# Performance work log

Measured on AMD Instinct MI355X. Metric: run time of the kernel, lower is better.

## Reference

```python
import jax, jax.numpy as jnp
from jax import lax

D_MODEL = 1024
BATCH = 32
SEQ = 2048
DEPTH = 1
DEC_BATCH = 128
DEC_SEQ = 8
PAST_LEN = 8192

POOL_WINDOWS = (2, 4, 8, 16)
N_POOL_GROUPS = len(POOL_WINDOWS)
POOL_WIDTH = D_MODEL // 2
POOL_GROUP_DIM = POOL_WIDTH // N_POOL_GROUPS
POOL_STATE = max(POOL_WINDOWS) - 1
ATTN_PATTERNS = ((128, 1), (512, 4), (2048, 16))
N_ATTN_GROUPS = len(ATTN_PATTERNS)
HEAD_DIM = 64
HEADS_PER_GROUP = 4
N_HEADS = N_ATTN_GROUPS * HEADS_PER_GROUP
QKV_WIDTH = N_HEADS * HEAD_DIM
ATTN_OUT_WIDTH = HEADS_PER_GROUP * HEAD_DIM
GATE_WIDTH = D_MODEL
IN_SPLITS = (POOL_WIDTH, POOL_WIDTH + QKV_WIDTH, POOL_WIDTH + 2 * QKV_WIDTH,
             POOL_WIDTH + 3 * QKV_WIDTH, POOL_WIDTH + 3 * QKV_WIDTH + GATE_WIDTH)
IN_WIDTH = POOL_WIDTH + 3 * QKV_WIDTH + 2 * GATE_WIDTH
D_FF = 4 * D_MODEL
QBLOCK = 128
EPS = 1e-6
F32 = jnp.float32


def rms_norm(x, w):
    x32 = x.astype(F32)
    y = x32 * lax.rsqrt(jnp.mean(jnp.square(x32), axis=-1, keepdims=True) + EPS)
    return y.astype(x.dtype) * w


def project(x, ln1, w_in, q_norm, k_norm):
    B, T, _ = x.shape
    p = jnp.einsum('btd,de->bte', rms_norm(x, ln1), w_in)
    a, q, k, v, g_a, g_b = jnp.split(p, IN_SPLITS, axis=-1)
    heads = lambda t: t.reshape(B, T, N_HEADS, HEAD_DIM)
    return a, rms_norm(heads(q), q_norm), rms_norm(heads(k), k_norm), heads(v), g_a, g_b


def causal_multiscale_pool(a, prev, pos0, lin, scale):
    B, T, _ = a.shape
    P = prev.shape[1]
    full = jnp.concatenate([prev, a], axis=1).astype(F32)
    cs = jnp.concatenate([jnp.zeros((B, 1, POOL_WIDTH), F32), lax.cumsum(full, axis=1)], axis=1)
    end = cs[:, P + 1:]
    pos = pos0 + jnp.arange(T)
    means = []
    for g, w in enumerate(POOL_WINDOWS):
        cg = slice(g * POOL_GROUP_DIM, (g + 1) * POOL_GROUP_DIM)
        start = cs[:, P + 1 - w:P + 1 - w + T, cg]
        cnt = jnp.minimum(pos + 1, w).astype(F32)[None, :, None]
        means.append((end[..., cg] - start) / cnt)
    diff = (jnp.concatenate(means, axis=-1) - a.astype(F32)).astype(a.dtype)
    z = jnp.einsum('btgc,gce->btge', diff.reshape(B, T, N_POOL_GROUPS, POOL_GROUP_DIM), lin)
    return z.reshape(B, T, POOL_WIDTH) * scale


def masked_softmax_stats(s, valid):
    s = jnp.where(valid, s, -jnp.inf)
    m = jnp.max(s, axis=-1, keepdims=True)
    p = jnp.exp(s - m)
    den = jnp.sum(p, axis=-1, keepdims=True)
    return p / den, (m + jnp.log(den))[..., 0]


def dilated_attention_prompt(q, k, v, dil, band):
    B, S, H, Dh = q.shape
    L = S // dil
    nb = -(-L // QBLOCK)
    Lp = nb * QBLOCK
    BD = B * dil

    def by_residue(x):
        x = x.reshape(B, L, dil, H, Dh).transpose(0, 2, 1, 3, 4).reshape(BD, L, H, Dh)
        return jnp.pad(x, ((0, 0), (0, Lp - L), (0, 0), (0, 0))).astype(F32)

    qr, kr, vr = by_residue(q), by_residue(k), by_residue(v)

    def band_rows(x):
        xp = jnp.pad(x, ((0, 0), (QBLOCK, 0), (0, 0), (0, 0)))
        prev = xp[:, :Lp].reshape(BD, nb, QBLOCK, H, Dh)
        cur = x.reshape(BD, nb, QBLOCK, H, Dh)
        return jnp.concatenate([prev, cur], axis=2)

    qb = qr.reshape(BD, nb, QBLOCK, H, Dh)
    kb, vb = band_rows(kr), band_rows(vr)
    s = jnp.einsum('bnqhd,bnkhd->bnhqk', qb, kb) * (HEAD_DIM ** -0.5)
    qi = jnp.arange(QBLOCK)[:, None]
    kj = jnp.arange(2 * QBLOCK)[None, :]
    dist = qi + QBLOCK - kj
    key_pos = jnp.arange(nb)[:, None, None] * QBLOCK - QBLOCK + kj[None]
    valid = (dist >= 0) & (dist <= band) & (key_pos >= 0)
    p, lse = masked_softmax_stats(s, valid[None, :, None])
    o = jnp.einsum('bnhqk,bnkhd->bnqhd', p, vb).reshape(BD, Lp, H, Dh)[:, :L]
    o = o.reshape(B, dil, L, H, Dh).transpose(0, 2, 1, 3, 4).reshape(B, S, H, Dh)
    lse = lse.transpose(0, 1, 3, 2).reshape(BD, Lp, H)[:, :L]
    lse = lse.reshape(B, dil, L, H).transpose(0, 2, 1, 3).reshape(B, S, H)
    return o, lse


def dilated_attention_sample(q, k_full, v_full, dil, band):
    B, T, H, Dh = q.shape
    Lw = k_full.shape[1] - T
    idx = Lw + jnp.arange(T)[:, None] - jnp.arange(band + 1)[None, :] * dil
    valid = idx >= 0
    idxc = jnp.maximum(idx, 0)
    kg = k_full[:, idxc].astype(F32)
    vg = v_full[:, idxc].astype(F32)
    s = jnp.einsum('bthd,btjhd->bthj', q.astype(F32), kg) * (HEAD_DIM ** -0.5)
    p, lse = masked_softmax_stats(s, valid[None, :, None, :])
    return jnp.einsum('bthj,btjhd->bthd', p, vg), lse


def combine_groups(outs, lses, dtype):
    wts = jax.nn.softmax(jnp.stack(lses, axis=0), axis=0)
    o = jnp.einsum('gbth,gbthd->bthd', wts, jnp.stack(outs, axis=0))
    B, T = o.shape[:2]
    return o.reshape(B, T, ATTN_OUT_WIDTH).astype(dtype)


def merge_and_mlp(x, a_mix, attn, g_a, g_b, w_pa, w_pb, w_o, ln2, w_up, w_down):
    branch_a = jnp.einsum('btc,cd->btd', a_mix, w_pa)
    branch_b = jnp.einsum('btc,cd->btd', attn, w_pb)
    mixed = jax.nn.sigmoid(g_a) * branch_a + jax.nn.sigmoid(g_b) * branch_b
    h = x + jnp.einsum('btd,de->bte', mixed, w_o)
    z = jnp.einsum('btd,df->btf', rms_norm(h, ln2), w_up)
    return h + jnp.einsum('btf,fd->btd', jnp.square(jax.nn.relu(z)), w_down)


def setup_inputs(seed: int = 0) -> dict:
    key = jax.random.key(seed)
    ks = jax.random.split(key, 20)
    nrm = lambda k, shape, sc: jax.random.normal(k, shape, F32) * sc
    return {
        'x_prompt': nrm(ks[0], (BATCH, SEQ, D_MODEL), 1.0),
        'x_sample': nrm(ks[1], (DEC_BATCH, DEC_SEQ, D_MODEL), 1.0),
        'state_pool': nrm(ks[2], (DEPTH, DEC_BATCH, POOL_STATE, POOL_WIDTH), 1.0),
        'cache_kv1': nrm(ks[3], (DEPTH, DEC_BATCH, min(ATTN_PATTERNS[0][0], PAST_LEN), 2, HEADS_PER_GROUP, HEAD_DIM), 1.0),
        'cache_kv2': nrm(ks[4], (DEPTH, DEC_BATCH, min(ATTN_PATTERNS[1][0], PAST_LEN), 2, HEADS_PER_GROUP, HEAD_DIM), 1.0),
        'cache_kv3': nrm(ks[5], (DEPTH, DEC_BATCH, min(ATTN_PATTERNS[2][0], PAST_LEN), 2, HEADS_PER_GROUP, HEAD_DIM), 1.0),
        'ln1': 1.0 + nrm(ks[6], (DEPTH, D_MODEL), 0.02),
        'w_in': nrm(ks[7], (DEPTH, D_MODEL, IN_WIDTH), D_MODEL ** -0.5),
        'q_norm': 1.0 + nrm(ks[8], (DEPTH, N_HEADS, HEAD_DIM), 0.02),
        'k_norm': 1.0 + nrm(ks[9], (DEPTH, N_HEADS, HEAD_DIM), 0.02),
        'pool_lin': nrm(ks[10], (DEPTH, N_POOL_GROUPS, POOL_GROUP_DIM, POOL_GROUP_DIM), POOL_GROUP_DIM ** -0.5),
        'pool_scale': 1.0 + nrm(ks[11], (DEPTH, POOL_WIDTH), 0.02),
        'w_pa': nrm(ks[12], (DEPTH, POOL_WIDTH, D_MODEL), POOL_WIDTH ** -0.5),
        'w_pb': nrm(ks[13], (DEPTH, ATTN_OUT_WIDTH, D_MODEL), ATTN_OUT_WIDTH ** -0.5),
        'w_o': nrm(ks[14], (DEPTH, D_MODEL, D_MODEL), D_MODEL ** -0.5),
        'ln2': 1.0 + nrm(ks[15], (DEPTH, D_MODEL), 0.02),
        'w_up': nrm(ks[16], (DEPTH, D_MODEL, D_FF), D_MODEL ** -0.5),
        'w_down': nrm(ks[17], (DEPTH, D_FF, D_MODEL), D_FF ** -0.5),
    }


def reference(x_prompt, x_sample, state_pool, cache_kv1, cache_kv2, cache_kv3, ln1, w_in, q_norm, k_norm,
              pool_lin, pool_scale, w_pa, w_pb, w_o, ln2, w_up, w_down):
    caches = (cache_kv1, cache_kv2, cache_kv3)
    yp, ys = x_prompt, x_sample
    pool_p, pool_s = [], []
    kv_p = [[] for _ in ATTN_PATTERNS]
    kv_s = [[] for _ in ATTN_PATTERNS]
    for l in range(DEPTH):
        a, q, k, v, g_a, g_b = project(yp, ln1[l], w_in[l], q_norm[l], k_norm[l])
        B, S = a.shape[:2]
        a_mix = causal_multiscale_pool(a, jnp.zeros((B, POOL_STATE, POOL_WIDTH), a.dtype), 0,
                                       pool_lin[l], pool_scale[l])
        pool_p.append(a[:, S - POOL_STATE:])
        outs, lses = [], []
        for g, (win, dil) in enumerate(ATTN_PATTERNS):
            hs = slice(g * HEADS_PER_GROUP, (g + 1) * HEADS_PER_GROUP)
            o, lse = dilated_attention_prompt(q[:, :, hs], k[:, :, hs], v[:, :, hs], dil, win // dil)
            outs.append(o)
            lses.append(lse)
            keep = min(win, S)
            kv_p[g].append(jnp.stack([k[:, S - keep:, hs], v[:, S - keep:, hs]], axis=2))
        yp = merge_and_mlp(yp, a_mix, combine_groups(outs, lses, yp.dtype), g_a, g_b,
                           w_pa[l], w_pb[l], w_o[l], ln2[l], w_up[l], w_down[l])

        a, q, k, v, g_a, g_b = project(ys, ln1[l], w_in[l], q_norm[l], k_norm[l])
        T = a.shape[1]
        a_mix = causal_multiscale_pool(a, state_pool[l], PAST_LEN, pool_lin[l], pool_scale[l])
        pool_s.append(jnp.concatenate([state_pool[l], a], axis=1)[:, T:])
        outs, lses = [], []
        for g, (win, dil) in enumerate(ATTN_PATTERNS):
            hs = slice(g * HEADS_PER_GROUP, (g + 1) * HEADS_PER_GROUP)
            buf = caches[g][l]
            k_full = jnp.concatenate([buf[:, :, 0], k[:, :, hs]], axis=1)
            v_full = jnp.concatenate([buf[:, :, 1], v[:, :, hs]], axis=1)
            o, lse = dilated_attention_sample(q[:, :, hs], k_full, v_full, dil, win // dil)
            outs.append(o)
            lses.append(lse)
            kv_s[g].append(jnp.stack([k_full[:, T:], v_full[:, T:]], axis=2))
        ys = merge_and_mlp(ys, a_mix, combine_groups(outs, lses, ys.dtype), g_a, g_b,
                           w_pa[l], w_pb[l], w_o[l], ln2[l], w_up[l], w_down[l])

    pool_prompt = jnp.stack(pool_p)
    kv1_prompt = jnp.stack(kv_p[0])
    kv2_prompt = jnp.stack(kv_p[1])
    kv3_prompt = jnp.stack(kv_p[2])
    pool_sample = jnp.stack(pool_s)
    kv1_sample = jnp.stack(kv_s[0])
    kv2_sample = jnp.stack(kv_s[1])
    kv3_sample = jnp.stack(kv_s[2])
    return (yp, ys, pool_prompt, kv1_prompt, kv2_prompt, kv3_prompt, pool_sample, kv1_sample, kv2_sample, kv3_sample)
```

## Files before the change

kernel.hip:

```cpp
#include <hip/hip_runtime.h>
#include <hip/hip_cooperative_groups.h>
#include <cstdio>
#include <cstdint>
namespace cg = cooperative_groups;
namespace pg8 {
#define PG8_LAS __attribute__((address_space(3)))
typedef unsigned short bf16_t;
typedef short bf16x8 __attribute__((ext_vector_type(8)));
typedef float f32x4 __attribute__((ext_vector_type(4)));
typedef unsigned u32x4 __attribute__((ext_vector_type(4)));
constexpr int BM = 256, BK = 64, HALF = 128, HTB = HALF * BK * 2  , STAGE_BYTES = 8 * HTB, NXCD = 8, WGM = 8;

__host__ __device__ __forceinline__ int lds_byte(int r, int c) { const int st = (r >> 4) * 2 + (c >> 5), rr = r & 15, cc = c & 31, ob = rr * 64 + cc * 2; return st * 1024 + (ob ^ (((ob >> 9) & 1) << 5)); }
__host__ __device__ __forceinline__ void stage_rc(int b, int& R, int& C) { const int st = b / 1024, sb = b % 1024, swz = sb ^ (((sb >> 9) & 1) << 5); R = (st >> 1) * 16 + swz / 64; C = (st & 1) * 32 + (swz % 64) / 2; }
__host__ __device__ __forceinline__ int perm32(int rho) { const int n = rho >> 4, i = rho & 15; return 8 * (i >> 2) + 4 * n + (i & 3); }

struct Unit { int pm, pn; };
struct Gemm { const bf16_t* A; const bf16_t* Bt; int M, N, K; };

struct StaticOrder {
    int nM, nN, nwg, G, c;
    __host__ __device__ void init(int M, int N, int G_, int c_) { nM = M / BM; nN = N / BM; nwg = nM * nN; G = G_; c = c_; }
    __host__ __device__ bool next(int i, Unit& u) const {
        const long L = (long)i * G + c; if (L >= nwg) return false;
// ... 231 lines not shown
#pragma unroll
            for (int ai = 0; ai < 2; ++ai)
#pragma unroll
                for (int m = 0; m < 4; ++m) { const int row = rbase + ai * 128 + m * 16;
#pragma unroll
                    for (int bj = 0; bj < 2; ++bj) { f32x4 v0 = acc[ai][bj][m][0], v1 = acc[ai][bj][m][1];
#pragma unroll
                        for (int i = 0; i < 4; ++i) { v0[i] = __builtin_amdgcn_rcpf(1.0f + __expf(-v0[i])); v1[i] = __builtin_amdgcn_rcpf(1.0f + __expf(-v1[i])); }
                        *(u32x4*)(G + (size_t)row * 1024 + cb + bj * 128) = pack8(v0, v1); } }
        }
    }
};
template <bool FIRST> struct EpiGate {
    static constexpr bool PERM = true, AFTER_DRAIN = false;
    const bf16_t* G; bf16_t* O;
    __device__ __forceinline__ void operator()(const f32x4 (&acc)[2][2][4][2], const Unit& u, int wr, int wc, int fr, int fq) const {
        const int rbase = u.pm * 256 + wr * 64 + fr, cb = u.pn * 256 + wc * 32 + fq * 8;
#pragma unroll
        for (int ai = 0; ai < 2; ++ai)
#pragma unroll
            for (int m = 0; m < 4; ++m) { const size_t ro = (size_t)(rbase + ai * 128 + m * 16) * 1024 + cb;
#pragma unroll
                for (int bj = 0; bj < 2; ++bj) { f32x4 g0, g1; unpack8(*(const u32x4*)(G + ro + bj * 128), g0, g1);
                    f32x4 v0 = acc[ai][bj][m][0] * g0, v1 = acc[ai][bj][m][1] * g1;
                    if (!FIRST) { f32x4 o0, o1; unpack8(*(const u32x4*)(O + ro + bj * 128), o0, o1); v0 += o0; v1 += o1; }
                    *(u32x4*)(O + ro + bj * 128) = pack8(v0, v1); }
                asm volatile("" ::: "memory"); }
    }
};
struct EpiH {
    static constexpr bool PERM = true, AFTER_DRAIN = false;
    const float *xp, *xs, *ln2; float* y; bf16_t* HN; float* SSP;
    __device__ __forceinline__ void operator()(const f32x4 (&acc)[2][2][4][2], const Unit& u, int wr, int wc, int fr, int fq) const {
        const int rbase = u.pm * 256 + wr * 64 + fr, cb = u.pn * 256 + wc * 32 + fq * 8;
        f32x4 w[2][2];
#pragma unroll
        for (int bj = 0; bj < 2; ++bj) { w[bj][0] = *(const f32x4*)(ln2 + cb + bj * 128); w[bj][1] = *(const f32x4*)(ln2 + cb + bj * 128 + 4); }
#pragma unroll
        for (int ai = 0; ai < 2; ++ai)
#pragma unroll
            for (int m = 0; m < 4; ++m) { const int row = rbase + ai * 128 + m * 16; const float* xr = (row < MP ? xp + (size_t)row * 1024 : xs + (size_t)(row - MP) * 1024) + cb;
                float ss = 0.f;
#pragma unroll
                for (int bj = 0; bj < 2; ++bj) { const f32x4 h0 = *(const f32x4*)(xr + bj * 128) + acc[ai][bj][m][0], h1 = *(const f32x4*)(xr + bj * 128 + 4) + acc[ai][bj][m][1];
                    float* yp = y + (size_t)row * 1024 + cb + bj * 128; *(f32x4*)yp = h0; *(f32x4*)(yp + 4) = h1;
                    ss += dot4(h0, h0) + dot4(h1, h1);
                    *(u32x4*)(HN + (size_t)row * 1024 + cb + bj * 128) = pack8(h0 * w[bj][0], h1 * w[bj][1]); }
                ss += __shfl_xor(ss, 16); ss += __shfl_xor(ss, 32);
                if (fq == 0) SSP[(size_t)row * 16 + u.pn * 4 + wc] = ss;
                asm volatile("" ::: "memory"); }
    }
};
struct EpiUp {
    static constexpr bool PERM = true, AFTER_DRAIN = false;
    const float* SSP; bf16_t* Z;
    __device__ __forceinline__ void operator()(const f32x4 (&acc)[2][2][4][2], const Unit& u, int wr, int wc, int fr, int fq) const {
        const int rbase = u.pm * 256 + wr * 64 + fr, cb = u.pn * 256 + wc * 32 + fq * 8;
#pragma unroll
        for (int ai = 0; ai < 2; ++ai)
#pragma unroll
            for (int m = 0; m < 4; ++m) { const int row = rbase + ai * 128 + m * 16; const f32x4* sp = (const f32x4*)(SSP + (size_t)row * 16);
                const f32x4 s4 = (sp[0] + sp[1]) + (sp[2] + sp[3]); const float rstd = __builtin_amdgcn_rsqf(((s4[0] + s4[1]) + (s4[2] + s4[3])) * (1.0f / 1024.0f) + EPS);
#pragma unroll
                for (int bj = 0; bj < 2; ++bj) { f32x4 v0 = acc[ai][bj][m][0] * rstd, v1 = acc[ai][bj][m][1] * rstd;
#pragma unroll
                    for (int i = 0; i < 4; ++i) { const float a = fmaxf(v0[i], 0.f), b = fmaxf(v1[i], 0.f); v0[i] = a * a; v1[i] = b * b; }
                    *(u32x4*)(Z + (size_t)row * FF + cb + bj * 128) = pack8(v0, v1); }
                asm volatile("" ::: "memory"); }
    }
};
struct EpiDown {
    static constexpr bool PERM = true, AFTER_DRAIN = false;
    float* y;
    __device__ __forceinline__ void operator()(const f32x4 (&acc)[2][2][4][2], const Unit& u, int wr, int wc, int fr, int fq) const {
        const int rbase = u.pm * 256 + wr * 64 + fr, cb = u.pn * 256 + wc * 32 + fq * 8;
#pragma unroll
        for (int ai = 0; ai < 2; ++ai)
#pragma unroll
            for (int m = 0; m < 4; ++m) { float* yr = y + (size_t)(rbase + ai * 128 + m * 16) * 1024 + cb;
#pragma unroll
                for (int bj = 0; bj < 2; ++bj) { float* yp = yr + bj * 128; const f32x4 a = *(const f32x4*)yp + acc[ai][bj][m][0], b = *(const f32x4*)(yp + 4) + acc[ai][bj][m][1]; *(f32x4*)yp = a; *(f32x4*)(yp + 4) = b; }
                asm volatile("" ::: "memory"); }
    }
};
template <bool PERMQK> __device__ __forceinline__ void p0_transpose_item(const float* W, int K, int N, bf16_t* WT, LAS float* scr, int item, int lane) {
    const int nblk = N / 32, kb = item / nblk, nb = item % nblk, k0 = 64 * kb, n0 = 32 * nb;
    int pn0 = n0;
    if (PERMQK) { if (n0 >= 512 && n0 < 2048) { const int tile = n0 >> 8, blk = (n0 >> 5) & 7, wc = blk >> 1, bj = blk & 1; pn0 = tile * 256 + bj * 128 + wc * 32; } }
#pragma unroll
    for (int i = 0; i < 32; ++i) { const int kk = 2 * i + (lane >> 5); scr[kk * 33 + (lane & 31)] = W[(size_t)(k0 + kk) * N + n0 + (lane & 31)]; }
    asm volatile("s_waitcnt lgkmcnt(0)" ::: "memory");
    const int c = lane & 7;
#pragma unroll
    for (int j = 0; j < 4; ++j) { const int n = (lane >> 3) + 8 * j; const LAS float* s = scr + (8 * c) * 33 + n;
        u32x4 o; o.x = pk2(s[0 * 33], s[1 * 33]); o.y = pk2(s[2 * 33], s[3 * 33]); o.z = pk2(s[4 * 33], s[5 * 33]); o.w = pk2(s[6 * 33], s[7 * 33]);
        *(u32x4*)(WT + (size_t)(pn0 + n) * K + k0 + 8 * c) = o; }
    asm volatile("s_waitcnt lgkmcnt(0)" ::: "memory");
}

__device__ __forceinline__ void p0_prologue(const Params& P, LAS unsigned char* lds, int gw, int NGW, int gtid, int NGT, int wave, int lane) {
    unsigned char* ws = P.ws;
    LAS float* scr = (LAS float*)(lds + wave * 16384);
    constexpr int I_IN = (D / 64) * (NIN / 32), I_PB = (256 / 64) * (D / 32), I_O = (D / 64) * (D / 32), I_UP = (D / 64) * (FF / 32), I_DN = (FF / 64) * (D / 32);
    constexpr int NITEMS = I_IN + I_PB + I_O + I_UP + I_DN;
    for (int it = gw; it < NITEMS; it += NGW) {
        int r = it;
        if (r < I_IN) { p0_transpose_item<true>(P.w_in, D, NIN, (bf16_t*)(ws + WS_WIN), scr, r, lane); continue; } r -= I_IN;
        if (r < I_PB) { p0_transpose_item<false>(P.w_pb, 256, D, (bf16_t*)(ws + WS_WPB), scr, r, lane); continue; } r -= I_PB;
        if (r < I_O) { p0_transpose_item<false>(P.w_o, D, D, (bf16_t*)(ws + WS_WO), scr, r, lane); continue; } r -= I_O;
        if (r < I_UP) { p0_transpose_item<false>(P.w_up, D, FF, (bf16_t*)(ws + WS_WUP), scr, r, lane); continue; } r -= I_UP;
        p0_transpose_item<false>(P.w_down, FF, D, (bf16_t*)(ws + WS_WDN), scr, r, lane);
    }
    {
        bf16_t* WE = (bf16_t*)(ws + WS_WEFF);
        for (int wi = gw; wi < 1024; wi += NGW) {
            const int ch = __builtin_amdgcn_readfirstlane(wi >> 4), d = (wi & 15) * 64 + lane, g = ch >> 4, c0 = (ch & 15) * 8;
            float a[8];
#pragma unroll
            for (int i = 0; i < 8; ++i) a[i] = 0.f;
            const float* lin = P.pool_lin + (size_t)(g * 128 + c0) * 128; const float* wp = P.w_pa + (size_t)(g * 128) * 1024 + d; const float* sc = P.pool_scale + g * 128;
#pragma unroll 16
            for (int e = 0; e < 128; ++e) { const float wv = wp[(size_t)e * 1024] * sc[e];
#pragma unroll
                for (int i = 0; i < 8; ++i) a[i] += lin[i * 128 + e] * wv; }
            u32x4 o; o.x = pk2(a[0], a[1]); o.y = pk2(a[2], a[3]); o.z = pk2(a[4], a[5]); o.w = pk2(a[6], a[7]);
            *(u32x4*)(WE + (size_t)d * 512 + g * 128 + c0) = o;
        }
    }
    {
        bf16_t* U = (bf16_t*)(ws + WS_U);
        f32x4 lw[4];
#pragma unroll
        for (int j = 0; j < 4; ++j) lw[j] = ((const f32x4*)P.ln1)[lane + 64 * j];
        for (int m0 = gw * 4; m0 < M; m0 += NGW * 4) {
            f32x4 v[4][4];
#pragma unroll
            for (int rr = 0; rr < 4; ++rr) { const int m = m0 + rr; const f32x4* xr = (const f32x4*)(m < MP ? P.xp + (size_t)m * D : P.xs + (size_t)(m - MP) * D) + lane;
#pragma unroll
                for (int j = 0; j < 4; ++j) v[rr][j] = __builtin_nontemporal_load(xr + 64 * j); }
#pragma unroll
            for (int rr = 0; rr < 4; ++rr) { float sq = 0.f;
#pragma unroll
                for (int j = 0; j < 4; ++j) sq += dot4(v[rr][j], v[rr][j]);
                const float rstd = __builtin_amdgcn_rsqf(wave_sum(sq) * (1.f / D) + EPS);
                u32x2* o8 = (u32x2*)(U + (size_t)(m0 + rr) * D) + lane;
#pragma unroll
                for (int j = 0; j < 4; ++j) { const f32x4 y = v[rr][j] * rstd * lw[j]; u32x2 o; o.x = cvt_pk_bf16(y[0], y[1]); o.y = cvt_pk_bf16(y[2], y[3]); o8[64 * j] = o; } }
        }
    }
}
constexpr int CW_COPY = 3584, CW_DONE = 3648;
constexpr int CH4 = 4096;
constexpr int NCH0 = SB * 120 * 128 / CH4, NCH1 = SB * 504 * 128 / CH4, NCH2 = SB * 2040 * 128 / CH4, NCHUNK = NCH0 + NCH1 + NCH2;
template <int G_> __device__ __forceinline__ void copy_chunk_g(const Params& P, int cl, int tid) {
    constexpr int Lw = 128 << (2 * G_), per_b = (Lw - 8) * 128;
    const f32x4* src = (const f32x4*)(G_ == 0 ? P.cache0 : (G_ == 1 ? P.cache1 : P.cache2)); f32x4* dst = (f32x4*)(P.out + o_kvs(G_));
    f32x4 v[8]; unsigned di[8];
#pragma unroll
    for (int k = 0; k < 8; ++k) { const unsigned f = (unsigned)cl * CH4 + tid + 512 * k, b = f / (unsigned)per_b, rem = f - b * per_b; di[k] = b * (Lw * 128) + rem; v[k] = __builtin_nontemporal_load(src + di[k] + 1024); }
#pragma unroll
    for (int k = 0; k < 8; ++k) __builtin_nontemporal_store(v[k], dst + di[k]);
}
__device__ __forceinline__ void copy_chunk(const Params& P, int c, int tid) {
    if (c < NCH0) copy_chunk_g<0>(P, c, tid); else if (c < NCH0 + NCH1) copy_chunk_g<1>(P, c - NCH0, tid); else copy_chunk_g<2>(P, c - NCH0 - NCH1, tid);
}
__device__ __forceinline__ void copy_fill(const Params& P, volatile LAS unsigned* MISC, int w, int tid, int G) {
    unsigned* ctl = (unsigned*)P.ws;
    __syncthreads();
    if (tid == 0) __hip_atomic_fetch_add(ctl + CW_DONE + 64 * w, 1u, __ATOMIC_RELAXED, __HIP_MEMORY_SCOPE_AGENT);
    for (;;) {
        if (tid == 0) { int c = -1;
            if (__hip_atomic_load(ctl + CW_DONE + 64 * w, __ATOMIC_RELAXED, __HIP_MEMORY_SCOPE_AGENT) < (unsigned)G) { const unsigned n = __hip_atomic_fetch_add(ctl + CW_COPY, 1u, __ATOMIC_RELAXED, __HIP_MEMORY_SCOPE_AGENT); if (n < (unsigned)NCHUNK) c = (int)n; }
            MISC[16] = (unsigned)c; }
        __syncthreads();
        const int c = (int)MISC[16];
        __syncthreads();
        if (c < 0) break;
        copy_chunk(P, c, tid);
    }
}
__device__ __forceinline__ void copy_rest(const Params& P, volatile LAS unsigned* MISC, int tid) {
    unsigned* ctl = (unsigned*)P.ws;
    for (;;) {
        if (tid == 0) { const unsigned n = __hip_atomic_fetch_add(ctl + CW_COPY, 1u, __ATOMIC_RELAXED, __HIP_MEMORY_SCOPE_AGENT); MISC[16] = n < (unsigned)NCHUNK ? n : 0xffffffffu; }
        __syncthreads();
        const int c = (int)MISC[16];
        __syncthreads();
        if (c < 0) break;
        copy_chunk(P, c, tid);
    }
}
__device__ __forceinline__ void copy_pool_state(const Params& P, int gtid, int NGT) {
    const f32x4* src = (const f32x4*)P.state_pool; f32x4* dst = (f32x4*)(P.out + O_POOLS);
    for (int i = gtid; i < SB * 7 * 128; i += NGT) { const int b = i / (7 * 128), rem = i - b * 7 * 128; dst[(size_t)b * 15 * 128 + rem] = src[(size_t)b * 15 * 128 + 8 * 128 + rem]; }
}
template <int W> __device__ __forceinline__ void pool_diff_item(const Params& P, int rq, int gidx, int lane) {
    const bf16_t* A = (const bf16_t*)(P.ws + WS_A); bf16_t* DF = (bf16_t*)(P.ws + WS_DIFF);
    const int row = rq * 4 + (lane >> 4), c0 = gidx * 128 + (lane & 15) * 8;
    f32x4 s0 = {0.f, 0.f, 0.f, 0.f}, s1 = {0.f, 0.f, 0.f, 0.f}, a0, a1; float inv;
    if (row < MP) { const int t = row & 2047; const int cnt = (t + 1 < W) ? t + 1 : W; inv = 1.0f / (float)cnt;
        u32x4 x[W];
#pragma unroll
        for (int j = 0; j < W; ++j) x[j] = *(const u32x4*)(A + (size_t)(row - (j <= t ? j : 0)) * 512 + c0);
        unpack8(x[0], a0, a1);
#pragma unroll
        for (int j = 0; j < W; ++j) { f32x4 y0, y1; unpack8(x[j], y0, y1); if (j <= t) { s0 += y0; s1 += y1; } } }
    else { const int sr = row - MP, b = sr >> 3, t = sr & 7; inv = 1.0f / (float)W;
        unpack8(*(const u32x4*)(A + (size_t)row * 512 + c0), a0, a1);
#pragma unroll
        for (int j = 0; j < W; ++j) { const int tt = t - j; f32x4 x0, x1;
            if (tt >= 0) unpack8(*(const u32x4*)(A + (size_t)(row - j) * 512 + c0), x0, x1);
            else { const float* sp = P.state_pool + (size_t)(b * 15 + 15 + tt) * 512 + c0; x0 = *(const f32x4*)sp; x1 = *(const f32x4*)(sp + 4); }
            s0 += x0; s1 += x1; } }
    *(u32x4*)(DF + (size_t)row * 512 + c0) = pack8(s0 * inv - a0, s1 * inv - a1);
}
template <int W> __device__ __forceinline__ void pool_diff_block(const Params& P, int blk, int gidx, int lane) {
    const bf16_t* A = (const bf16_t*)(P.ws + WS_A); bf16_t* DF = (bf16_t*)(P.ws + WS_DIFF);
    const int row0 = blk * 64 + (lane >> 4) * 16, t0 = row0 & 2047, c0 = gidx * 128 + (lane & 15) * 8;
    const bf16_t* ap = A + (size_t)row0 * 512 + c0;
    u32x4 x[16 + W - 1];
#pragma unroll
    for (int k = 0; k < 16 + W - 1; ++k) { const int dt = k - (W - 1); x[k] = (t0 + dt >= 0) ? *(const u32x4*)(ap + dt * 512) : (u32x4){0u, 0u, 0u, 0u}; }
    f32x4 s0 = {0.f, 0.f, 0.f, 0.f}, s1 = {0.f, 0.f, 0.f, 0.f};
#pragma unroll
    for (int k = 0; k < W - 1; ++k) { f32x4 y0, y1; unpack8(x[k], y0, y1); s0 += y0; s1 += y1; }
#pragma unroll
    for (int i = 0; i < 16; ++i) { f32x4 a0, a1, z0, z1; unpack8(x[W - 1 + i], a0, a1); s0 += a0; s1 += a1;
        const int t = t0 + i; const float inv = 1.0f / (float)((t + 1 < W) ? t + 1 : W);
        *(u32x4*)(DF + (size_t)(row0 + i) * 512 + c0) = pack8(s0 * inv - a0, s1 * inv - a1);
        unpack8(x[i], z0, z1); s0 -= z0; s1 -= z1; }
}
__device__ __forceinline__ void pool_diff(const Params& P, int gw, int NGW, int lane) {
    for (int wi = gw; wi < (MP / 64) * 4; wi += NGW) { const int blk = wi >> 2, gidx = wi & 3;
        if (gidx == 0) pool_diff_block<2>(P, blk, 0, lane); else if (gidx == 1) pool_diff_block<4>(P, blk, 1, lane); else if (gidx == 2) pool_diff_block<8>(P, blk, 2, lane); else pool_diff_block<16>(P, blk, 3, lane); }
    for (int wi = gw; wi < MS; wi += NGW) { const int rq = (MP >> 2) + (wi >> 2), gidx = wi & 3;
        if (gidx == 0) pool_diff_item<2>(P, rq, 0, lane); else if (gidx == 1) pool_diff_item<4>(P, rq, 1, lane); else if (gidx == 2) pool_diff_item<8>(P, rq, 2, lane); else pool_diff_item<16>(P, rq, 3, lane); }
}
typedef short s16x4 __attribute__((ext_vector_type(4)));
__device__ __forceinline__ s16x4 vtr(const LAS unsigned char* p) { return __builtin_bit_cast(s16x4, __builtin_amdgcn_ds_read_tr16_b64_v4i16((LAS s16x4*)p)); }
__device__ __forceinline__ void attn_prompt_unit(const Params& P, LAS unsigned char* vl, int u, int lane) {
    const int g = u >> 13; int rem = u & 8191; const int b = rem >> 8; rem &= 255; const int h = rem >> 6; const int idx = rem & 63;
    const int sh = 2 * g, L = 2048 >> sh, tsh = 6 - sh;
    const int r = idx >> tsh, qt = idx & ((1 << tsh) - 1), mq0 = qt * 32;
    const int ql = lane & 15, q = lane >> 4;
    const size_t hb = (size_t)b * 524288 + (size_t)r * (L * 256) + (size_t)h * (L * 64);
    const bf16_t* Qb = (const bf16_t*)(P.ws + WS_QG) + (size_t)g * M * 256 + hb; const bf16_t* Kb = (const bf16_t*)(P.ws + WS_KG) + (size_t)g * MP * 256 + hb; const bf16_t* Vb = (const bf16_t*)(P.ws + WS_VT) + (size_t)g * MP * 256 + hb;
    const float NEG = -1e30f;
    bf16x8 qf[2][2];
#pragma unroll
    for (int a = 0; a < 2; ++a) { const bf16_t* qp = Qb + (mq0 + 16 * a + ql) * 64 + 8 * q; qf[a][0] = *(const bf16x8*)qp; qf[a][1] = *(const bf16x8*)(qp + 32); }
    const int krow = 8 * (ql >> 2) + (ql & 3);
    f32x4 s[2][5][2];
#pragma unroll
    for (int c = 0; c < 5; ++c) { const int kc0 = mq0 - 128 + 32 * c;
        if (kc0 >= 0) {
            bf16x8 kf[2][2];
#pragma unroll
            for (int tt = 0; tt < 2; ++tt) { const bf16_t* kp = Kb + (kc0 + krow + 4 * tt) * 64 + 8 * q; kf[tt][0] = *(const bf16x8*)kp; kf[tt][1] = *(const bf16x8*)(kp + 32); }
#pragma unroll
            for (int a = 0; a < 2; ++a)
#pragma unroll
                for (int tt = 0; tt < 2; ++tt) { f32x4 x = {0.f, 0.f, 0.f, 0.f}; x = __builtin_amdgcn_mfma_f32_16x16x32_bf16(kf[tt][0], qf[a][0], x, 0, 0, 0); x = __builtin_amdgcn_mfma_f32_16x16x32_bf16(kf[tt][1], qf[a][1], x, 0, 0, 0);
                    const int d0 = (mq0 + 16 * a + ql) - (kc0 + 8 * q + 4 * tt);
                    if (c == 0 || c == 4) {
#pragma unroll
                        for (int i = 0; i < 4; ++i) if ((unsigned)(d0 - i) > 128u) x[i] = NEG; }
                    s[a][c][tt] = x; }
        } else {
#pragma unroll
            for (int a = 0; a < 2; ++a) { s[a][c][0] = (f32x4){NEG, NEG, NEG, NEG}; s[a][c][1] = s[a][c][0]; }
        } }
    u32x4 vr[5][4];
#pragma unroll
    for (int c = 0; c < 4; ++c) { const int kc0 = mq0 - 128 + 32 * c;
        if (kc0 >= 0) {
#pragma unroll
            for (int k = 0; k < 4; ++k) { const int p = lane + 64 * k; vr[c][k] = *(const u32x4*)(Vb + (kc0 + (p >> 3)) * 64 + (p & 7) * 8); } } }
    float mx[2], l[2];
#pragma unroll
    for (int a = 0; a < 2; ++a) { float m_ = NEG;
#pragma unroll
        for (int c = 0; c < 5; ++c)
#pragma unroll
            for (int tt = 0; tt < 2; ++tt) m_ = fmaxf(m_, fmaxf(fmaxf(s[a][c][tt][0], s[a][c][tt][1]), fmaxf(s[a][c][tt][2], s[a][c][tt][3])));
        m_ = fmaxf(m_, __shfl_xor(m_, 16)); m_ = fmaxf(m_, __shfl_xor(m_, 32));
        float l_ = 0.f;
#pragma unroll
        for (int c = 0; c < 5; ++c)
#pragma unroll
            for (int tt = 0; tt < 2; ++tt)
#pragma unroll
                for (int i = 0; i < 4; ++i) { const float p = __builtin_amdgcn_exp2f(s[a][c][tt][i] - m_); s[a][c][tt][i] = p; l_ += p; }
        l_ += __shfl_xor(l_, 16); l_ += __shfl_xor(l_, 32);
        mx[a] = m_; l[a] = l_; }
    f32x4 o[2][4];
#pragma unroll
    for (int a = 0; a < 2; ++a)
#pragma unroll
        for (int dt = 0; dt < 4; ++dt) o[a][dt] = (f32x4){0.f, 0.f, 0.f, 0.f};
#pragma unroll
    for (int c = 0; c < 5; ++c) { const int kc0 = mq0 - 128 + 32 * c;
        if (c == 1) {
#pragma unroll
            for (int k = 0; k < 4; ++k) { const int p = lane + 64 * k; vr[4][k] = *(const u32x4*)(Vb + (mq0 + (p >> 3)) * 64 + (p & 7) * 8); } }
        if (kc0 >= 0) {
            asm volatile("" ::: "memory");
#pragma unroll
            for (int k = 0; k < 4; ++k) { const int p = lane + 64 * k; *(LAS u32x4*)(vl + (p >> 3) * 144 + (p & 7) * 16) = vr[c][k]; }
            asm volatile("s_waitcnt lgkmcnt(0)" ::: "memory");
            bf16x8 pb[2];
#pragma unroll
            for (int a = 0; a < 2; ++a) { u32x4 pw; pw.x = cvt_pk_bf16(s[a][c][0][0], s[a][c][0][1]); pw.y = cvt_pk_bf16(s[a][c][0][2], s[a][c][0][3]); pw.z = cvt_pk_bf16(s[a][c][1][0], s[a][c][1][1]); pw.w = cvt_pk_bf16(s[a][c][1][2], s[a][c][1][3]); pb[a] = __builtin_bit_cast(bf16x8, pw); }
#pragma unroll
            for (int dt = 0; dt < 4; ++dt) { const LAS unsigned char* tp = vl + (8 * q + (ql >> 2)) * 144 + (16 * dt + 4 * (ql & 3)) * 2;
                const s16x4 t0 = vtr(tp), t1 = vtr(tp + 4 * 144);
                const bf16x8 vf = {t0[0], t0[1], t0[2], t0[3], t1[0], t1[1], t1[2], t1[3]};
#pragma unroll
                for (int a = 0; a < 2; ++a) o[a][dt] = __builtin_amdgcn_mfma_f32_16x16x32_bf16(vf, pb[a], o[a][dt], 0, 0, 0); }
            asm volatile("" ::: "memory");
        } }
#pragma unroll
    for (int a = 0; a < 2; ++a) { const float il = 1.0f / l[a];
        const int tok = b * 2048 + (mq0 + 16 * a + ql) * (1 << sh) + r;
        bf16_t* og = (bf16_t*)(P.ws + WS_OG) + ((size_t)g * MP + tok) * 256 + h * 64 + 4 * q;
#pragma unroll
        for (int dt = 0; dt < 4; ++dt) { u32x2 w; w.x = cvt_pk_bf16(o[a][dt][0] * il, o[a][dt][1] * il); w.y = cvt_pk_bf16(o[a][dt][2] * il, o[a][dt][3] * il); *(u32x2*)(og + dt * 16) = w; }
        if (q == 0) ((float*)(P.ws + WS_LSE))[((size_t)g * MP + tok) * 4 + h] = mx[a] + __builtin_amdgcn_logf(l[a]); }
}
__device__ __forceinline__ void attn_sample_item(const Params& P, int it, int lane) {
    const int b = it >> 5, t = (it >> 2) & 7, h = it & 3, kg = lane >> 4, dl = lane & 15;
    float m = -1e30f, l = 0.f; f32x4 acc = {0.f, 0.f, 0.f, 0.f};
#pragma unroll 1
    for (int g = 0; g < 3; ++g) {
        const int sh = 2 * g, dil = 1 << sh, Lw = 128 << sh;
        const u32x2 qw = *(const u32x2*)((const bf16_t*)(P.ws + WS_QG) + (size_t)g * M * 256 + (size_t)(MP + b * 8 + t) * 256 + h * 64 + 4 * dl);
        const f32x4 q4 = {bflo(qw.x), bfhi(qw.x), bflo(qw.y), bfhi(qw.y)};
        const float* cache = (g == 0 ? P.cache0 : (g == 1 ? P.cache1 : P.cache2)) + (size_t)b * Lw * 512; const float* newr = P.out + o_kvs(g) + (size_t)b * Lw * 512;
#pragma unroll 1
        for (int bt = 0; bt < 3; ++bt) {
            asm volatile("" ::: "memory");
            f32x4 k4[11], v4[11];
#pragma unroll
            for (int u = 0; u < 11; ++u) { const int j = 4 * (bt * 11 + u) + kg; const int jj = j <= 128 ? j : 128; const int idx = Lw + t - jj * dil;
                const float* rowp = (idx < Lw ? cache + (size_t)idx * 512 : newr + (size_t)(idx - 8) * 512) + h * 64 + 4 * dl;
                k4[u] = *(const f32x4*)rowp; v4[u] = *(const f32x4*)(rowp + 256); }
#pragma unroll
            for (int u = 0; u < 11; ++u) { const int j = 4 * (bt * 11 + u) + kg;
                float s = dot4(q4, k4[u]); s += __shfl_xor(s, 1); s += __shfl_xor(s, 2); s += __shfl_xor(s, 4); s += __shfl_xor(s, 8);
                if (j > 128) s = -1e30f;
                const float mn = fmaxf(m, s), al = __builtin_amdgcn_exp2f(m - mn), p = __builtin_amdgcn_exp2f(s - mn);
                l = l * al + p; acc = acc * al + v4[u] * p; m = mn; }
        }
    }
    float mm = fmaxf(m, __shfl_xor(m, 16)); mm = fmaxf(mm, __shfl_xor(mm, 32));
    const float f = __builtin_amdgcn_exp2f(m - mm); l *= f; acc = acc * f;
    l += __shfl_xor(l, 16); l += __shfl_xor(l, 32);
#pragma unroll
    for (int i = 0; i < 4; ++i) { acc[i] += __shfl_xor(acc[i], 16); acc[i] += __shfl_xor(acc[i], 32); }
    if (kg == 0) { const float il = 1.0f / l; u32x2 w; w.x = cvt_pk_bf16(acc[0] * il, acc[1] * il); w.y = cvt_pk_bf16(acc[2] * il, acc[3] * il);
        *(u32x2*)((bf16_t*)(P.ws + WS_ATTN) + (size_t)(MP + b * 8 + t) * 256 + h * 64 + 4 * dl) = w; }
}
__device__ __forceinline__ void attn_combine(const Params& P, int gtid, int NGT) {
    const bf16_t* OG = (const bf16_t*)(P.ws + WS_OG); const float* LSE = (const float*)(P.ws + WS_LSE); bf16_t* AT = (bf16_t*)(P.ws + WS_ATTN);
    for (int it = gtid; it < MP * 32; it += NGT) { const int row = it >> 5, c8 = it & 31, h = c8 >> 3;
        const float l0 = LSE[((size_t)0 * MP + row) * 4 + h], l1 = LSE[((size_t)1 * MP + row) * 4 + h], l2 = LSE[((size_t)2 * MP + row) * 4 + h];
        const float mx = fmaxf(l0, fmaxf(l1, l2)); float w0 = __builtin_amdgcn_exp2f(l0 - mx), w1 = __builtin_amdgcn_exp2f(l1 - mx), w2 = __builtin_amdgcn_exp2f(l2 - mx);
        const float inv = 1.0f / (w0 + w1 + w2); w0 *= inv; w1 *= inv; w2 *= inv;
        f32x4 a0, a1, b0, b1, c0, c1;
        unpack8(*(const u32x4*)(OG + ((size_t)0 * MP + row) * 256 + c8 * 8), a0, a1); unpack8(*(const u32x4*)(OG + ((size_t)1 * MP + row) * 256 + c8 * 8), b0, b1); unpack8(*(const u32x4*)(OG + ((size_t)2 * MP + row) * 256 + c8 * 8), c0, c1);
        *(u32x4*)(AT + (size_t)row * 256 + c8 * 8) = pack8(a0 * w0 + b0 * w1 + c0 * w2, a1 * w0 + b1 * w1 + c1 * w2); }
}

#define XB_TMO      128
#define XB_XCNT(j)  (256  + 64 * (j))
#define XB_XSUB(j)  (1280 + 64 * (j))
#define XB_XGEN(j)  (2304 + 64 * (j))
#define XB_TOP      3328
#define XB_TOPGEN   3392
#define XCD_BAR_WORDS 3456
#define XB_SPIN_CAP (1u << 18)

__device__ __forceinline__ unsigned xb_ld(unsigned* p)              { return __hip_atomic_load(p, __ATOMIC_RELAXED, __HIP_MEMORY_SCOPE_AGENT); }
__device__ __forceinline__ unsigned xb_add(unsigned* p, unsigned v) { return __hip_atomic_fetch_add(p, v, __ATOMIC_RELAXED, __HIP_MEMORY_SCOPE_AGENT); }
__device__ __forceinline__ unsigned xb_xcc_id() { return (unsigned)__builtin_amdgcn_s_getreg((3 << 11) | 20) & 0xFu; }
#define XB_SPIN(cond, bar) do { unsigned _sp = 0; while (cond) { __builtin_amdgcn_s_sleep(1); \
    if ((++_sp & 255u) == 0u) { if (xb_ld(&(bar)[XB_TMO])) break; if (_sp > XB_SPIN_CAP) { atomicAdd(&(bar)[XB_TMO], 1u); break; } } } } while (0)

struct XcdBarrier {
    unsigned* bar; unsigned x;
    volatile LAS unsigned* st;
};

__device__ __forceinline__ XcdBarrier xcd_barrier_post(unsigned* bar, volatile LAS unsigned* st) {
    XcdBarrier b; b.bar = bar; b.x = xb_xcc_id(); b.st = st;
    if (threadIdx.x == 0) (void)xb_add(&bar[XB_XCNT(b.x)], 1u);
    return b;
}
__device__ __forceinline__ void xcd_barrier_complete(unsigned* bar, unsigned x, unsigned& nloc, unsigned& nx) {
    const unsigned G = gridDim.x * gridDim.y * gridDim.z;
    unsigned sum, cnt, mine, sp = 0u;
    for (;;) {
        sum = 0u; cnt = 0u; mine = 0u;
#pragma unroll
        for (unsigned j = 0; j < 16; ++j) { const unsigned c = xb_ld(&bar[XB_XCNT(j)]); sum += c; cnt += (c > 0u) ? 1u : 0u; mine = (j == x) ? c : mine; }
        if (sum == G) break;
        __builtin_amdgcn_s_sleep(1);
        if ((++sp & 255u) == 0u) { if (xb_ld(&bar[XB_TMO])) break; if (sp > XB_SPIN_CAP) { atomicAdd(&bar[XB_TMO], 1u); break; } }
    }
    nloc = mine > 0u ? mine : 1u; nx = cnt > 0u ? cnt : 1u;
}

__device__ __forceinline__ void xcd_barrier(const XcdBarrier& b) {
    asm volatile("s_waitcnt vmcnt(0)" ::: "memory");
    __syncthreads();
    if (threadIdx.x == 0) {
        unsigned* bar = b.bar;
        __builtin_amdgcn_s_waitcnt(0);
        unsigned nloc = b.st[0], nx = b.st[1];
        if (nloc == 0u) { xcd_barrier_complete(bar, b.x, nloc, nx); b.st[0] = nloc; b.st[1] = nx; }
        const unsigned old = xb_add(&bar[XB_XSUB(b.x)], 1u);
        const unsigned gen = old / nloc;
        if (old + 1u == (gen + 1u) * nloc) {
            __builtin_amdgcn_fence(__ATOMIC_RELEASE, "agent");
            asm volatile("s_waitcnt vmcnt(0)" ::: "memory");
            const unsigned og = xb_add(&bar[XB_TOP], 1u);
            const unsigned tg = og / nx;
            if (og + 1u == (tg + 1u) * nx) xb_add(&bar[XB_TOPGEN], 1u);
            else XB_SPIN(xb_ld(&bar[XB_TOPGEN]) == tg, bar);
            __builtin_amdgcn_fence(__ATOMIC_ACQUIRE, "agent");
            xb_add(&bar[XB_XGEN(b.x)], 1u);
            asm volatile("s_waitcnt vmcnt(0)" ::: "memory");
        } else {
            XB_SPIN(xb_ld(&bar[XB_XGEN(b.x)]) == gen, bar);
            __builtin_amdgcn_fence(__ATOMIC_ACQUIRE, "agent");
            asm volatile("s_waitcnt vmcnt(0)" ::: "memory");
        }
    }
    __syncthreads();
}

constexpr int LDS_BYTES = 131072 + 1024;
__global__ void __launch_bounds__(512, 2) fwd_megakernel(Params P) {
    extern __shared__ __attribute__((aligned(16))) unsigned char lds_raw[];
    LAS unsigned char* lds = (LAS unsigned char*)lds_raw;
    const int tid = threadIdx.x, lane = tid & 63, wave = __builtin_amdgcn_readfirstlane(tid >> 6);
    volatile LAS unsigned* MISC = (volatile LAS unsigned*)(lds + 131072);
    if (tid < 64) MISC[tid] = 0u;
    __syncthreads();
    if (P.ws == nullptr) cg::this_grid().sync();
    XcdBarrier xbar = xcd_barrier_post((unsigned*)P.ws, MISC + 8);
    const int G = gridDim.x, bx = blockIdx.x;
    const int gw = bx * 8 + wave, NGW = G * 8, gtid = bx * 512 + tid, NGT = G * 512;
    unsigned char* ws = P.ws;
    p0_prologue(P, lds, gw, NGW, gtid, NGT, wave, lane);
    copy_pool_state(P, gtid, NGT);
    xcd_barrier(xbar);
    { pg8::Gemm g{(const bf16_t*)(ws + WS_U), (const bf16_t*)(ws + WS_WIN), M, NIN, D}; pg8::StaticOrder S; S.init(M, NIN, G, bx);
      EpiIn E{(bf16_t*)(ws + WS_A), (bf16_t*)(ws + WS_QG), (bf16_t*)(ws + WS_KG), (bf16_t*)(ws + WS_VT), (bf16_t*)(ws + WS_GA), (bf16_t*)(ws + WS_GB), P.out, P.q_norm, P.k_norm};
      pg8::gemm_phase<EpiIn, pg8::StaticOrder, true, true>(lds, g, S, E); }
    xcd_barrier(xbar);
    {
        const int npu = (3 * 8192 - gw + NGW - 1) / NGW, nsi = gw < 4096 ? (4096 - gw + NGW - 1) / NGW : 0, first_s = (bx & 1) ? 0 : npu;
#pragma unroll 1
        for (int i = 0; i < npu + nsi; ++i) {
            if (i >= first_s && i < first_s + nsi) attn_sample_item(P, gw + (i - first_s) * NGW, lane);
            else attn_prompt_unit(P, lds + wave * 4608, gw + (i < first_s ? i : i - nsi) * NGW, lane);
        }
    }
    pool_diff(P, gw, NGW, lane);
    xcd_barrier(xbar);
    { pg8::Gemm g{(const bf16_t*)(ws + WS_DIFF), (const bf16_t*)(ws + WS_WEFF), M, D, 512}; pg8::StaticOrder S; S.init(M, D, G, bx);
      EpiGate<true> E{(const bf16_t*)(ws + WS_GA), (bf16_t*)(ws + WS_MIX)};
      pg8::gemm_phase<EpiGate<true>, pg8::StaticOrder, true, true>(lds, g, S, E); }
    attn_combine(P, gtid, NGT);
    xcd_barrier(xbar);
    { pg8::Gemm g{(const bf16_t*)(ws + WS_ATTN), (const bf16_t*)(ws + WS_WPB), M, D, 256}; pg8::StaticOrder S; S.init(M, D, G, bx);
      EpiGate<false> E{(const bf16_t*)(ws + WS_GB), (bf16_t*)(ws + WS_MIX)};
      pg8::gemm_phase<EpiGate<false>, pg8::StaticOrder, true, true>(lds, g, S, E); }
    xcd_barrier(xbar);
    { pg8::Gemm g{(const bf16_t*)(ws + WS_MIX), (const bf16_t*)(ws + WS_WO), M, D, D}; pg8::StaticOrder S; S.init(M, D, G, bx);
      EpiH E{P.xp, P.xs, P.ln2, P.out + O_Y, (bf16_t*)(ws + WS_HN), (float*)(ws + WS_SSP)};
      pg8::gemm_phase<EpiH, pg8::StaticOrder, true, true>(lds, g, S, E); }
    xcd_barrier(xbar);
    { pg8::Gemm g{(const bf16_t*)(ws + WS_HN), (const bf16_t*)(ws + WS_WUP), M, FF, D}; pg8::StaticOrder S; S.init(M, FF, G, bx);
      EpiUp E{(const float*)(ws + WS_SSP), (bf16_t*)(ws + WS_Z)};
      pg8::gemm_phase<EpiUp, pg8::StaticOrder, true, true>(lds, g, S, E); }
    xcd_barrier(xbar);
    { pg8::Gemm g{(const bf16_t*)(ws + WS_Z), (const bf16_t*)(ws + WS_WDN), M, D, FF}; pg8::StaticOrder S; S.init(M, D, G, bx);
      EpiDown E{P.out + O_Y};
      pg8::gemm_phase<EpiDown, pg8::StaticOrder, true, true>(lds, g, S, E); }
    copy_rest(P, MISC, tid);
}
}

extern "C" void kernel_launch(void* const* d_in, const int* in_sizes, int n_in, void* d_out, int out_size, void* d_ws, size_t ws_size, hipStream_t stream) {
    using namespace mk;
    static int grid = 0;
    if (grid == 0) {
        if (n_in != 18 || (size_t)out_size != O_END || ws_size < WS_END) { fprintf(stderr, "kernel_launch: unexpected sizes: n_in %d out %d (want %zu) ws %zu (want %zu)\n", n_in, out_size, (size_t)O_END, ws_size, (size_t)WS_END); grid = -1; return; }
        int dev = 0, cus = 0, per_cu = 0;
        if (hipGetDevice(&dev) != hipSuccess || hipDeviceGetAttribute(&cus, hipDeviceAttributeMultiprocessorCount, dev) != hipSuccess) { grid = -1; return; }
        if (hipFuncSetAttribute((const void*)fwd_megakernel, hipFuncAttributeMaxDynamicSharedMemorySize, LDS_BYTES) != hipSuccess) { fprintf(stderr, "kernel_launch: hipFuncSetAttribute failed\n"); grid = -1; return; }
        if (hipOccupancyMaxActiveBlocksPerMultiprocessor(&per_cu, (const void*)fwd_megakernel, 512, LDS_BYTES) != hipSuccess || per_cu < 1) { fprintf(stderr, "kernel_launch: occupancy query gave %d\n", per_cu); per_cu = 1; }
        (void)hipGetLastError();
        grid = cus * 1;
    }
    if (grid < 0) return;
    if (hipMemsetAsync(d_ws, 0, 16384, stream) != hipSuccess) { fprintf(stderr, "kernel_launch: memset failed\n"); return; }
    Params p{};
    p.xp = (const float*)d_in[0]; p.xs = (const float*)d_in[1]; p.state_pool = (const float*)d_in[2]; p.cache0 = (const float*)d_in[3]; p.cache1 = (const float*)d_in[4]; p.cache2 = (const float*)d_in[5];
    p.ln1 = (const float*)d_in[6]; p.w_in = (const float*)d_in[7]; p.q_norm = (const float*)d_in[8]; p.k_norm = (const float*)d_in[9]; p.pool_lin = (const float*)d_in[10]; p.pool_scale = (const float*)d_in[11];
    p.w_pa = (const float*)d_in[12]; p.w_pb = (const float*)d_in[13]; p.w_o = (const float*)d_in[14]; p.ln2 = (const float*)d_in[15]; p.w_up = (const float*)d_in[16]; p.w_down = (const float*)d_in[17];
    p.out = (float*)d_out; p.ws = (unsigned char*)d_ws;
    void* args[] = {&p};
    hipError_t e = hipLaunchCooperativeKernel((const void*)fwd_megakernel, dim3(grid), dim3(512), args, LDS_BYTES, stream);
    if (e != hipSuccess) fprintf(stderr, "kernel_launch: cooperative launch failed: %s (grid %d)\n", hipGetErrorString(e), grid);
}
```

Measured before the change: 2.756 ms.

## Dedicate some blocks to KV cache copy during down-projection GEMM

During the final down-projection GEMM, 48 of the 256 blocks skip the GEMM and copy KV window buffers in parallel with it. The other 208 blocks split the GEMM tiles among themselves and signal completion through a counter. Copy chunks are now claimed two at a time with 16 loads in flight per claim. The attention masking is also applied to every key chunk instead of only the edge ones, and a barrier asm now waits on lgkmcnt. The trade-off is fewer blocks on the GEMM in return for overlapping it with the memory-bound copy.

```diff
diff --git a/kernel.hip b/kernel.hip
--- a/kernel.hip
+++ b/kernel.hip
@@ -407,6 +407,7 @@
 constexpr int CW_COPY = 3584, CW_DONE = 3648;
 constexpr int CH4 = 4096;
 constexpr int NCH0 = SB * 120 * 128 / CH4, NCH1 = SB * 504 * 128 / CH4, NCH2 = SB * 2040 * 128 / CH4, NCHUNK = NCH0 + NCH1 + NCH2;
+static_assert(NCHUNK % 2 == 0, "chunks are claimed in pairs");
 template <int G_> __device__ __forceinline__ void copy_chunk_g(const Params& P, int cl, int tid) {
     constexpr int Lw = 128 << (2 * G_), per_b = (Lw - 8) * 128;
     const f32x4* src = (const f32x4*)(G_ == 0 ? P.cache0 : (G_ == 1 ? P.cache1 : P.cache2)); f32x4* dst = (f32x4*)(P.out + o_kvs(G_));
@@ -437,12 +438,38 @@
 __device__ __forceinline__ void copy_rest(const Params& P, volatile LAS unsigned* MISC, int tid) {
     unsigned* ctl = (unsigned*)P.ws;
     for (;;) {
-        if (tid == 0) { const unsigned n = __hip_atomic_fetch_add(ctl + CW_COPY, 1u, __ATOMIC_RELAXED, __HIP_MEMORY_SCOPE_AGENT); MISC[16] = n < (unsigned)NCHUNK ? n : 0xffffffffu; }
+        if (tid == 0) { const unsigned n = __hip_atomic_fetch_add(ctl + CW_COPY, 2u, __ATOMIC_RELAXED, __HIP_MEMORY_SCOPE_AGENT); MISC[16] = n + 1 < (unsigned)NCHUNK ? n : 0xffffffffu; }
         __syncthreads();
         const int c = (int)MISC[16];
         __syncthreads();
         if (c < 0) break;
-        copy_chunk(P, c, tid);
+        copy_chunk(P, c, tid); copy_chunk(P, c + 1, tid);
+    }
+}
+__device__ __forceinline__ void chunk_ptrs(const Params& P, int c, int k, int tid, const f32x4*& src, f32x4*& dst) {
+    if (c < NCH0) { const unsigned f = (unsigned)c * CH4 + tid + 512 * k, b = f / 15360u, off = b * (128 * 128) + (f - b * 15360u); src = (const f32x4*)P.cache0 + off + 1024; dst = (f32x4*)(P.out + O_KVS0) + off; }
+    else if (c < NCH0 + NCH1) { const unsigned f = (unsigned)(c - NCH0) * CH4 + tid + 512 * k, b = f / 64512u, off = b * (512 * 128) + (f - b * 64512u); src = (const f32x4*)P.cache1 + off + 1024; dst = (f32x4*)(P.out + O_KVS1) + off; }
+    else { const unsigned f = (unsigned)(c - NCH0 - NCH1) * CH4 + tid + 512 * k, b = f / 261120u, off = b * (2048 * 128) + (f - b * 261120u); src = (const f32x4*)P.cache2 + off + 1024; dst = (f32x4*)(P.out + O_KVS2) + off; }
+}
+__device__ __forceinline__ void copy_beside(const Params& P, volatile LAS unsigned* MISC, int tid, unsigned nwork) {
+    unsigned* ctl = (unsigned*)P.ws;
+    for (;;) {
+        if (tid == 0) { int c = -1;
+            if (__hip_atomic_load(ctl + CW_DONE, __ATOMIC_RELAXED, __HIP_MEMORY_SCOPE_AGENT) < nwork) { const unsigned n = __hip_atomic_fetch_add(ctl + CW_COPY, 2u, __ATOMIC_RELAXED, __HIP_MEMORY_SCOPE_AGENT); if (n + 1 < (unsigned)NCHUNK) c = (int)n; }
+            MISC[16] = (unsigned)c; }
+        __syncthreads();
+        const int c = (int)MISC[16];
+        __syncthreads();
+        if (c < 0) break;
+        f32x4 v[16];
+#pragma unroll
+        for (int j = 0; j < 2; ++j)
+#pragma unroll
+            for (int k = 0; k < 8; ++k) { const f32x4* src; f32x4* dst; chunk_ptrs(P, c + j, k, tid, src, dst); v[j * 8 + k] = __builtin_nontemporal_load(src); }
+#pragma unroll
+        for (int j = 0; j < 2; ++j)
+#pragma unroll
+            for (int k = 0; k < 8; ++k) { const f32x4* src; f32x4* dst; chunk_ptrs(P, c + j, k, tid, src, dst); __builtin_nontemporal_store(v[j * 8 + k], dst); }
     }
 }
 __device__ __forceinline__ void copy_pool_state(const Params& P, int gtid, int NGT) {
@@ -517,9 +544,8 @@
 #pragma unroll
                 for (int tt = 0; tt < 2; ++tt) { f32x4 x = {0.f, 0.f, 0.f, 0.f}; x = __builtin_amdgcn_mfma_f32_16x16x32_bf16(kf[tt][0], qf[a][0], x, 0, 0, 0); x = __builtin_amdgcn_mfma_f32_16x16x32_bf16(kf[tt][1], qf[a][1], x, 0, 0, 0);
                     const int d0 = (mq0 + 16 * a + ql) - (kc0 + 8 * q + 4 * tt);
-                    if (c == 0 || c == 4) {
-#pragma unroll
-                        for (int i = 0; i < 4; ++i) if ((unsigned)(d0 - i) > 128u) x[i] = NEG; }
+#pragma unroll
+                    for (int i = 0; i < 4; ++i) if ((unsigned)(d0 - i) > 128u) x[i] = NEG;
                     s[a][c][tt] = x; }
         } else {
 #pragma unroll
@@ -572,7 +598,7 @@
                 const bf16x8 vf = {t0[0], t0[1], t0[2], t0[3], t1[0], t1[1], t1[2], t1[3]};
 #pragma unroll
                 for (int a = 0; a < 2; ++a) o[a][dt] = __builtin_amdgcn_mfma_f32_16x16x32_bf16(vf, pb[a], o[a][dt], 0, 0, 0); }
-            asm volatile("" ::: "memory");
+            asm volatile("s_waitcnt lgkmcnt(0)" ::: "memory");
         } }
 #pragma unroll
     for (int a = 0; a < 2; ++a) { const float il = 1.0f / l[a];
@@ -741,9 +767,12 @@
       EpiUp E{(const float*)(ws + WS_SSP), (bf16_t*)(ws + WS_Z)};
       pg8::gemm_phase<EpiUp, pg8::StaticOrder, true, true>(lds, g, S, E); }
     xcd_barrier(xbar);
-    { pg8::Gemm g{(const bf16_t*)(ws + WS_Z), (const bf16_t*)(ws + WS_WDN), M, D, FF}; pg8::StaticOrder S; S.init(M, D, G, bx);
+    if (G == 256 && bx >= 208) copy_beside(P, MISC, tid, 208u);
+    else { pg8::Gemm g{(const bf16_t*)(ws + WS_Z), (const bf16_t*)(ws + WS_WDN), M, D, FF}; pg8::StaticOrder S; S.init(M, D, G == 256 ? 208 : G, bx);
       EpiDown E{P.out + O_Y};
-      pg8::gemm_phase<EpiDown, pg8::StaticOrder, true, true>(lds, g, S, E); }
+      pg8::gemm_phase<EpiDown, pg8::StaticOrder, true, true>(lds, g, S, E);
+      __syncthreads();
+      if (tid == 0) __hip_atomic_fetch_add((unsigned*)P.ws + CW_DONE, 1u, __ATOMIC_RELAXED, __HIP_MEMORY_SCOPE_AGENT); }
     copy_rest(P, MISC, tid);
 }
 }
```

After: 2.685 ms. 2.6% less time.
